# Performance work log

Measured on AMD Instinct MI355X. Metric: run time of the kernel, lower is better.

Reference implementation:

```python
"""Hybrid decoder block: parallel RG-LRU + S5 token mixers with sigmoid-gated merge, post-LN DeepNorm residuals, squared-ReLU MLP.

Inputs: x (BATCH, SEQ, D_MODEL) float32 plus per-layer parameters stacked on a leading DEPTH axis.
Output: (BATCH, SEQ, D_MODEL).

Per layer:
  z = x @ W_in, split into [rglru_x | rglru_gate | ssm_u | gate_A | gate_B]
  y_A = (RG-LRU(conv4(rglru_x)) * gelu(rglru_gate)) @ W_A
  y_B = GLU(gelu(S5(ssm_u)))                       -> D_MODEL
  x   = LN(alpha * x + (sigmoid(gate_A) * y_A + sigmoid(gate_B) * y_B) @ W_out)
  x   = LN(alpha * x + relu(x @ W_up + b_up)^2 @ W_down + b_down)
"""
import math
import jax, jax.numpy as jnp
from jax import lax

D_MODEL = 2048
BATCH = 2
SEQ = 8192
DEPTH = 1

D_RNN = D_MODEL
RG_HEADS = 16
RG_HEAD_DIM = D_RNN // RG_HEADS
CONV_WIDTH = 4
RG_C = 8.0
D_SSM = D_MODEL // 2
SSM_GROUP = 16
SSM_GROUPS = D_SSM // SSM_GROUP
SSM_STATE = 64
D_FF = 4 * D_MODEL
D_IN = 2 * D_RNN + D_SSM + 2 * D_MODEL
LN_EPS = 1e-5


def _layernorm(x, g, b):
    xf = x.astype(jnp.float32)
    mu = jnp.mean(xf, axis=-1, keepdims=True)
    var = jnp.mean(jnp.square(xf - mu), axis=-1, keepdims=True)
    y = (xf - mu) * lax.rsqrt(var + LN_EPS)
    return (y * g.astype(jnp.float32) + b.astype(jnp.float32)).astype(x.dtype)


def _real_linear_scan(a, b):
    def combine(c1, c2):
        a1, b1 = c1
        a2, b2 = c2
        return a1 * a2, a2 * b1 + b2
    _, h = lax.associative_scan(combine, (a, b), axis=1)
    return h


def _complex_linear_scan(a_re, a_im, b_re, b_im):
    def combine(c1, c2):
        a1r, a1i, b1r, b1i = c1
        a2r, a2i, b2r, b2i = c2
        ar = a2r * a1r - a2i * a1i
        ai = a2r * a1i + a2i * a1r
        br = a2r * b1r - a2i * b1i + b2r
        bi = a2r * b1i + a2i * b1r + b2i
        return ar, ai, br, bi
    _, _, h_re, h_im = lax.associative_scan(combine, (a_re, a_im, b_re, b_im), axis=1)
    return h_re, h_im


def _causal_depthwise_conv(x, w, bias):
    c = x.shape[-1]
    y = lax.conv_general_dilated(
        x, w[:, None, :].astype(x.dtype), window_strides=(1,),
        padding=[(CONV_WIDTH - 1, 0)], dimension_numbers=("NWC", "WIO", "NWC"),
        feature_group_count=c)
    return y + bias


def _rglru_branch(xr, gate, conv_w, conv_b, wa, ba, wx, bx, lam, w_a_out):
    bsz, s, _ = xr.shape
    xc = _causal_depthwise_conv(xr, conv_w, conv_b)
    xh = xc.reshape(bsz, s, RG_HEADS, RG_HEAD_DIM)
    r = jax.nn.sigmoid(jnp.einsum("bshi,hij->bshj", xh, wa) + ba).reshape(bsz, s, D_RNN)
    i = jax.nn.sigmoid(jnp.einsum("bshi,hij->bshj", xh, wx) + bx).reshape(bsz, s, D_RNN)
    log_a = (-RG_C * r.astype(jnp.float32)) * jax.nn.softplus(-lam.astype(jnp.float32))
    a = jnp.exp(log_a)
    mult = jnp.sqrt(-jnp.expm1(2.0 * log_a))
    b = mult * (i.astype(jnp.float32) * xc.astype(jnp.float32))
    h = _real_linear_scan(a, b).astype(xr.dtype)
    return (h * jax.nn.gelu(gate)) @ w_a_out


def _s5_branch(u, a_re, a_im, log_dt, b_re, b_im, c_re, c_im, d, glu_w, glu_v):
    bsz, s, _ = u.shape
    uf = u.astype(jnp.float32).reshape(bsz, s, SSM_GROUPS, SSM_GROUP)
    dt = jnp.exp(log_dt.astype(jnp.float32))[:, None]
    lr = jnp.minimum(a_re.astype(jnp.float32), -1e-4)
    li = a_im.astype(jnp.float32)
    mag = jnp.exp(lr * dt)
    lbr = mag * jnp.cos(li * dt)
    lbi = mag * jnp.sin(li * dt)
    zr, zi = lbr - 1.0, lbi
    den = lr * lr + li * li
    fr = (zr * lr + zi * li) / den
    fi = (zi * lr - zr * li) / den
    br32, bi32 = b_re.astype(jnp.float32), b_im.astype(jnp.float32)
    bbr = fr[..., None] * br32 - fi[..., None] * bi32
    bbi = fr[..., None] * bi32 + fi[..., None] * br32
    bu_re = jnp.einsum("bsgh,gph->bsgp", uf, bbr)
    bu_im = jnp.einsum("bsgh,gph->bsgp", uf, bbi)
    shp = (1, s, SSM_GROUPS, SSM_STATE)
    h_re, h_im = _complex_linear_scan(jnp.broadcast_to(lbr, shp), jnp.broadcast_to(lbi, shp),
                                      bu_re, bu_im)
    y = (jnp.einsum("bsgp,ghp->bsgh", h_re, c_re.astype(jnp.float32))
         - jnp.einsum("bsgp,ghp->bsgh", h_im, c_im.astype(jnp.float32))
         + d.astype(jnp.float32) * uf)
    y = jax.nn.gelu(y.reshape(bsz, s, D_SSM)).astype(u.dtype)
    return (y @ glu_w) * jax.nn.sigmoid(y @ glu_v)


def setup_inputs(seed: int = 0) -> dict:
    key = jax.random.key(seed)
    ks = jax.random.split(key, 32)
    L = DEPTH
    beta = (8.0 * DEPTH) ** -0.25

    def nrm(k, shape, scale):
        return jax.random.normal(k, shape, jnp.float32) * scale

    x = nrm(ks[0], (BATCH, SEQ, D_MODEL), 1.0)
    w_in = nrm(ks[1], (L, D_MODEL, D_IN), D_MODEL ** -0.5)
    conv_w = nrm(ks[2], (L, CONV_WIDTH, D_RNN), CONV_WIDTH ** -0.5)
    conv_b = nrm(ks[3], (L, D_RNN), 0.01)
    rg_wa = nrm(ks[4], (L, RG_HEADS, RG_HEAD_DIM, RG_HEAD_DIM), RG_HEAD_DIM ** -0.5)
    rg_ba = nrm(ks[5], (L, RG_HEADS, RG_HEAD_DIM), 0.01)
    rg_wx = nrm(ks[6], (L, RG_HEADS, RG_HEAD_DIM, RG_HEAD_DIM), RG_HEAD_DIM ** -0.5)
    rg_bx = nrm(ks[7], (L, RG_HEADS, RG_HEAD_DIM), 0.01)
    a_c = jax.random.uniform(ks[8], (L, D_RNN), jnp.float32, 0.9, 0.999)
    a0 = a_c ** (1.0 / RG_C)
    rg_lambda = jnp.log(a0) - jnp.log1p(-a0)
    w_a_out = nrm(ks[9], (L, D_RNN, D_MODEL), D_RNN ** -0.5)
    n = jnp.arange(SSM_STATE, dtype=jnp.float32)
    ssm_a_re = -0.5 + nrm(ks[10], (L, SSM_GROUPS, SSM_STATE), 0.01)
    ssm_a_im = math.pi * n + nrm(ks[11], (L, SSM_GROUPS, SSM_STATE), 0.01)
    ssm_log_dt = jax.random.uniform(ks[12], (L, SSM_GROUPS), jnp.float32,
                                    math.log(1e-3), math.log(1e-1))
    ssm_b_re = nrm(ks[13], (L, SSM_GROUPS, SSM_STATE, SSM_GROUP), (2.0 * SSM_GROUP) ** -0.5)
    ssm_b_im = nrm(ks[14], (L, SSM_GROUPS, SSM_STATE, SSM_GROUP), (2.0 * SSM_GROUP) ** -0.5)
    ssm_c_re = nrm(ks[15], (L, SSM_GROUPS, SSM_GROUP, SSM_STATE), (0.5 * SSM_STATE) ** -0.5)
    ssm_c_im = nrm(ks[16], (L, SSM_GROUPS, SSM_GROUP, SSM_STATE), (0.5 * SSM_STATE) ** -0.5)
    ssm_d = nrm(ks[17], (L, SSM_GROUPS, SSM_GROUP), 1.0)
    glu_w = nrm(ks[18], (L, D_SSM, D_MODEL), D_SSM ** -0.5)
    glu_v = nrm(ks[19], (L, D_SSM, D_MODEL), D_SSM ** -0.5)
    w_out = nrm(ks[20], (L, D_MODEL, D_MODEL), beta * D_MODEL ** -0.5)
    ln1_g = 1.0 + nrm(ks[21], (L, D_MODEL), 0.02)
    ln1_b = nrm(ks[22], (L, D_MODEL), 0.02)
    mlp_w_up = nrm(ks[23], (L, D_MODEL, D_FF), beta * D_MODEL ** -0.5)
    mlp_b_up = nrm(ks[24], (L, D_FF), 0.01)
    mlp_w_down = nrm(ks[25], (L, D_FF, D_MODEL), beta * D_FF ** -0.5)
    mlp_b_down = nrm(ks[26], (L, D_MODEL), 0.01)
    ln2_g = 1.0 + nrm(ks[27], (L, D_MODEL), 0.02)
    ln2_b = nrm(ks[28], (L, D_MODEL), 0.02)
    return {"x": x, "w_in": w_in, "conv_w": conv_w, "conv_b": conv_b,
            "rg_wa": rg_wa, "rg_ba": rg_ba, "rg_wx": rg_wx, "rg_bx": rg_bx,
            "rg_lambda": rg_lambda, "w_a_out": w_a_out,
            "ssm_a_re": ssm_a_re, "ssm_a_im": ssm_a_im, "ssm_log_dt": ssm_log_dt,
            "ssm_b_re": ssm_b_re, "ssm_b_im": ssm_b_im, "ssm_c_re": ssm_c_re,
            "ssm_c_im": ssm_c_im, "ssm_d": ssm_d, "glu_w": glu_w, "glu_v": glu_v,
            "w_out": w_out, "ln1_g": ln1_g, "ln1_b": ln1_b,
            "mlp_w_up": mlp_w_up, "mlp_b_up": mlp_b_up, "mlp_w_down": mlp_w_down,
            "mlp_b_down": mlp_b_down, "ln2_g": ln2_g, "ln2_b": ln2_b}


def reference(x, w_in, conv_w, conv_b, rg_wa, rg_ba, rg_wx, rg_bx, rg_lambda, w_a_out,
              ssm_a_re, ssm_a_im, ssm_log_dt, ssm_b_re, ssm_b_im, ssm_c_re, ssm_c_im,
              ssm_d, glu_w, glu_v, w_out, ln1_g, ln1_b, mlp_w_up, mlp_b_up,
              mlp_w_down, mlp_b_down, ln2_g, ln2_b):
    alpha = (2.0 * DEPTH) ** 0.25
    splits = [D_RNN, 2 * D_RNN, 2 * D_RNN + D_SSM, 2 * D_RNN + D_SSM + D_MODEL]
    for l in range(DEPTH):
        z = x @ w_in[l]
        xr, gate_r, u_s, g_a, g_b = jnp.split(z, splits, axis=-1)
        y_a = _rglru_branch(xr, gate_r, conv_w[l], conv_b[l], rg_wa[l], rg_ba[l],
                            rg_wx[l], rg_bx[l], rg_lambda[l], w_a_out[l])
        y_b = _s5_branch(u_s, ssm_a_re[l], ssm_a_im[l], ssm_log_dt[l], ssm_b_re[l],
                         ssm_b_im[l], ssm_c_re[l], ssm_c_im[l], ssm_d[l], glu_w[l], glu_v[l])
        mix = jax.nn.sigmoid(g_a) * y_a + jax.nn.sigmoid(g_b) * y_b
        x = _layernorm(alpha * x + mix @ w_out[l], ln1_g[l], ln1_b[l])
        h = jnp.square(jax.nn.relu(x @ mlp_w_up[l] + mlp_b_up[l])) @ mlp_w_down[l] + mlp_b_down[l]
        x = _layernorm(alpha * x + h, ln2_g[l], ln2_b[l])
    return x
```

## Files before the change

### kernel.hip

```cpp
#include <hip/hip_runtime.h>
#include <hip/hip_cooperative_groups.h>
#include <cstdio>
#include <cstdint>

typedef unsigned short bf16_t;
constexpr int NB = 2, SEQ = 8192, M = NB * SEQ, D = 2048, HEADS = 16, HD = 128, DSSM = 1024, NG = 64, GS = 16, NP = 64, DFF = 8192, DIN = 9216;
constexpr int O_XR = 0, O_GR = 2048, O_U = 4096, O_GA = 5120, O_GB = 7168;
constexpr float ALPHA = 1.189207115002721f;
constexpr float LN_EPS = 1e-5f;
enum { I_X = 0, I_WIN, I_CONVW, I_CONVB, I_WA, I_BA, I_WX, I_BX, I_LAM, I_WAOUT, I_ARE, I_AIM, I_LOGDT, I_BRE, I_BIM, I_CRE, I_CIM, I_SD, I_GLUW, I_GLUV, I_WOUT,
       I_LN1G, I_LN1B, I_WUP, I_BUP, I_WDOWN, I_BDOWN, I_LN2G, I_LN2B, N_IN };

constexpr size_t MiB = 1u << 20;
constexpr size_t WS_CTL = 0;
constexpr size_t WS_S5LAM = 1 * MiB;
constexpr size_t WS_S5BBR = WS_S5LAM + 64 * 1024;
constexpr size_t WS_S5BBI = WS_S5BBR + 256 * 1024;
constexpr size_t WS_WIN = 2 * MiB;
constexpr size_t WS_WA = WS_WIN + 36 * MiB;
constexpr size_t WS_WGLU = WS_WA + 8 * MiB;
constexpr size_t WS_WOUT = WS_WGLU + 8 * MiB;
constexpr size_t WS_WUP = WS_WOUT + 8 * MiB;
constexpr size_t WS_WDOWN = WS_WUP + 32 * MiB;
constexpr size_t WS_X1B = WS_WDOWN + 32 * MiB;
// ... 365 lines not shown
#pragma unroll
            for (int m = 0; m < 4; ++m)
#pragma unroll
                for (int n = 0; n < 2; ++n) acc[a][b][m][n] = (f32x4){0.f, 0.f, 0.f, 0.f};
    bf16x8 At[4][2], B0[2][2], B1[2][2];
    const char* cA = (const char*)g.A + (size_t)cur.pm * tstepA; const char* cB = (const char*)g.Bt + (size_t)cur.pn * tstepB;
    S.a_ready(cur);
    PG8_STAGE(PG8_SB(0, 0), cB, voffB); PG8_STAGE(PG8_SB(0, 1), cB + hstepB, voffB); PG8_STAGE(PG8_SA(0, 0), cA, voffA); PG8_STAGE(PG8_SA(0, 1), cA + hstepA, voffA);
    if (wr == 1) PG8_BAR;
    PG8_WAIT_V(2); PG8_BAR;
    PG8_STAGE(PG8_SB(1, 0), cB + kstep, voffB); PG8_STAGE(PG8_SA(1, 0), cA + kstep, voffA); PG8_STAGE(PG8_SB(1, 1), cB + hstepB + kstep, voffB);
    PG8_WAIT_V(6); PG8_BAR;
    for (;;) {
        const bool has_next = S.next(ui + 1, nxt);
        const char* nA = has_next ? (const char*)g.A + (size_t)nxt.pm * tstepA : cA; const char* nB = has_next ? (const char*)g.Bt + (size_t)nxt.pn * tstepB : cB;
        for (int t = 0; t < nt; t += 2) {
            const bool last = (t == nt - 2);
            const char* a1 = cA + (size_t)(t + 1) * kstep;
            const char* a2 = last ? nA : cA + (size_t)(t + 2) * kstep; const char* b2 = last ? nB : cB + (size_t)(t + 2) * kstep;
            const char* a3 = a2 + kstep; const char* b3 = b2 + kstep;
            if (last && has_next) S.a_ready(nxt);
            PG8_LDB(B0, 0, 0); PG8_LDB(B1, 0, 1); PG8_SCHED; PG8_LDA(At, 0, 0); PG8_STAGE(PG8_SA(1, 1), a1 + hstepA, voffA);
            PG8_WAIT_V(8); PG8_WAIT_L(0); PG8_BAR; PG8_MMA(0, 0, At, B0); PG8_MMA(0, 1, At, B1); PG8_BAR; PG8_SCHED;
            PG8_LDA(At, 0, 1); PG8_STAGE(PG8_SB(0, 0), b2, voffB); PG8_STAGE(PG8_SB(0, 1), b2 + hstepB, voffB); PG8_STAGE(PG8_SA(0, 0), a2, voffA);
            PG8_WAIT_V(8); PG8_WAIT_L(0); PG8_BAR; PG8_MMA(1, 0, At, B0); PG8_MMA(1, 1, At, B1); PG8_BAR; PG8_SCHED;
            PG8_LDB(B0, 1, 0); PG8_LDB(B1, 1, 1); PG8_SCHED; PG8_LDA(At, 1, 0); PG8_STAGE(PG8_SA(0, 1), a2 + hstepA, voffA);
            PG8_WAIT_V(8); PG8_WAIT_L(0); PG8_BAR; PG8_MMA(0, 0, At, B0); PG8_MMA(0, 1, At, B1); PG8_BAR; PG8_SCHED;
            PG8_LDA(At, 1, 1); PG8_STAGE(PG8_SB(1, 0), b3, voffB); PG8_STAGE(PG8_SB(1, 1), b3 + hstepB, voffB); PG8_STAGE(PG8_SA(1, 0), a3, voffA);
            PG8_WAIT_V(8); PG8_WAIT_L(0); PG8_BAR; PG8_MMA(1, 0, At, B0); PG8_MMA(1, 1, At, B1); PG8_BAR; PG8_SCHED;
        }
        if constexpr (ALIGN_EPI) { if (wr == 0) PG8_BAR; }
        E(acc, cur, wr, wc, fr, fq); S.done(cur);
        if (!has_next) break;
#pragma unroll
        for (int a = 0; a < 2; ++a)
#pragma unroll
            for (int b = 0; b < 2; ++b)
#pragma unroll
                for (int m = 0; m < 4; ++m)
#pragma unroll
                    for (int n = 0; n < 2; ++n) acc[a][b][m][n] = (f32x4){0.f, 0.f, 0.f, 0.f};
        cur = nxt; cA = nA; cB = nB; ++ui;
        if constexpr (ALIGN_EPI) { if (wr == 1) PG8_BAR; }
    }
    PG8_WAIT_V(0);
    if constexpr (!ALIGN_EPI) { if (wr == 0) PG8_BAR; }
    PG8_BAR;
#undef PG8_SA
#undef PG8_SB
#undef PG8_STAGE
#undef PG8_LDA
#undef PG8_LDB
#undef PG8_MMA
#undef PG8_WAIT_V
#undef PG8_WAIT_L
#undef PG8_BAR
#undef PG8_SCHED
}
}

namespace scan {
#define SLAS __attribute__((address_space(3)))
typedef short bf16x8 __attribute__((ext_vector_type(8)));
typedef float f32x16 __attribute__((ext_vector_type(16)));
typedef float f32x4 __attribute__((ext_vector_type(4)));
typedef unsigned u32x4 __attribute__((ext_vector_type(4)));
typedef unsigned u32x2 __attribute__((ext_vector_type(2)));
typedef __bf16 bf16x2v __attribute__((ext_vector_type(2)));
typedef float f32x2v __attribute__((ext_vector_type(2)));
#define MFMA32(a, b, c) __builtin_amdgcn_mfma_f32_32x32x16_bf16((a), (b), (c), 0, 0, 0)
__device__ __forceinline__ unsigned pk2c(float a, float b) { f32x2v f = {a, b}; bf16x2v r = __builtin_convertvector(f, bf16x2v); return __builtin_bit_cast(unsigned, r); }
__device__ __forceinline__ bf16x8 pack8(float a0, float a1, float a2, float a3, float a4, float a5, float a6, float a7) {
    u32x4 p; p.x = pk2c(a0, a1); p.y = pk2c(a2, a3); p.z = pk2c(a4, a5); p.w = pk2c(a6, a7); return __builtin_bit_cast(bf16x8, p); }
__device__ __forceinline__ int crow(int i, int hf) { return (i & 3) + 8 * (i >> 2) + 4 * hf; }
__device__ __forceinline__ float sigm(float x) { return __builtin_amdgcn_rcpf(1.f + __expf(-x)); }
__device__ __forceinline__ float gelu_t(float x) { const float u = 1.5957691216057308f * (x + 0.044715f * x * x * x); return x * sigm(u); }

constexpr int RG_NC = 32, RG_L = SEQ / RG_NC, RG_STEPS = RG_L / 16, RG_NS = NB * RG_NC;
constexpr int S5_NC = 256, S5_L = SEQ / S5_NC, S5_NS = NB * S5_NC, S5_UNITS = (S5_NS / 32) * NG;
constexpr size_t WS_RGP = WS_X1B, WS_RGS = WS_RGP + 512 * 1024, WS_RGH = WS_RGS + 512 * 1024;
constexpr size_t WS_S5S = WS_X1B + 2 * MiB, WS_S5H = WS_S5S + 16 * MiB;
static_assert(WS_S5H + 16 * MiB <= WS_Z, "scan scratch fits the X1B region");
constexpr int RG_HB_LDS = 51200;

__device__ __forceinline__ void rglru_pack_weights(const float* __restrict__ wa, const float* __restrict__ wx, bf16_t* RGW, int idx) {
    const int lane = idx & 63, ks = (idx >> 6) & 7, gate = (idx >> 9) & 1, w4 = (idx >> 10) & 3, hd = idx >> 12;
    const float* p = (gate ? wx : wa) + (size_t)hd * HD * HD + (size_t)(16 * ks + 8 * (lane >> 5)) * HD + w4 * 32 + (lane & 31);
    ((bf16x8*)RGW)[idx] = pack8(p[0], p[HD], p[2 * HD], p[3 * HD], p[4 * HD], p[5 * HD], p[6 * HD], p[7 * HD]);
}
template <bool PASS_B>
__device__ __forceinline__ void rglru_pass(SLAS unsigned char* lds, bf16_t* Z, const float* __restrict__ conv_w, const float* __restrict__ conv_b, const bf16_t* __restrict__ RGW, const float* __restrict__ ba,
                                           const float* __restrict__ bxp, const float* __restrict__ lam, float* RGP, float* RGS, const float* RGH, int bx, int G) {
    const int tid = threadIdx.x, lane = tid & 63, wave = __builtin_amdgcn_readfirstlane(tid >> 6), hb = wave >> 2, w4 = wave & 3, t4 = tid & 255;
    const int col = lane & 31, hf = lane >> 5;
    SLAS unsigned char* base = lds + hb * RG_HB_LDS;
    for (int ub = bx; ub < 256; ub += G) {
        const int unit = 2 * ub + hb, hd = unit & 15, sp = unit >> 4;
        const int cs = t4 >> 7, cch = t4 & 127, s_conv = 2 * sp + cs, chc = hd * HD + cch;
        const int cconv = s_conv % RG_NC;
        const bf16_t* zx = Z + (size_t)((s_conv / RG_NC) * SEQ + cconv * RG_L) * DIN + O_XR + chc;
        const float cw0 = conv_w[0 * D + chc], cw1 = conv_w[1 * D + chc], cw2 = conv_w[2 * D + chc], cw3 = conv_w[3 * D + chc], cb = conv_b[chc];
        float x1 = 0.f, x2 = 0.f, x3 = 0.f;
        if (cconv > 0) { x1 = bf2f(zx[-(ptrdiff_t)DIN]); x2 = bf2f(zx[-2 * (ptrdiff_t)DIN]); x3 = bf2f(zx[-3 * (ptrdiff_t)DIN]); }
        const int s_scan = 2 * sp + hf, ch = hd * HD + w4 * 32 + col;
        bf16_t* zg = Z + (size_t)((s_scan / RG_NC) * SEQ + (s_scan % RG_NC) * RG_L) * DIN + O_GR + ch;
        const float bav = ba[ch], bxv = bxp[ch], lac = -8.f * log1pf(expf(-lam[ch]));
        bf16x8 Br[8], Bi[8];
        {
            const bf16x8* wf = (const bf16x8*)RGW + (size_t)((hd * 4 + w4) * 2) * 8 * 64 + lane;
#pragma unroll
            for (int ks = 0; ks < 8; ++ks) { Br[ks] = wf[ks * 64]; Bi[ks] = wf[(8 + ks) * 64]; }
        }
        float h = PASS_B ? RGH[(size_t)s_scan * D + ch] : 0.f, P = 1.f;
        bf16_t cur[16];
#pragma unroll
        for (int k = 0; k < 16; ++k) cur[k] = zx[(size_t)k * DIN];
        for (int step = 0; step < RG_STEPS; ++step) {
            const int pb = step & 1;
            SLAS bf16_t* At = (SLAS bf16_t*)(base + pb * 8704); SLAS float* Ft = (SLAS float*)(base + 17408 + pb * 16896);
            bf16_t gg[16];
            if (PASS_B) {
#pragma unroll
                for (int i = 0; i < 16; ++i) gg[i] = zg[(size_t)(16 * step + i) * DIN];
            }
#pragma unroll
            for (int k = 0; k < 16; ++k) {
                const float x0 = bf2f(cur[k]);
                const float xc = cw0 * x3 + cw1 * x2 + cw2 * x1 + cw3 * x0 + cb;
                x3 = x2; x2 = x1; x1 = x0;
                const int row = (k & 3) + 8 * (k >> 2) + 4 * cs;
                At[row * 136 + cch] = (bf16_t)(pk2c(xc, 0.f) & 0xffffu); Ft[row * 132 + cch] = xc;
            }
            if (step + 1 < RG_STEPS) {
#pragma unroll
                for (int k = 0; k < 16; ++k) cur[k] = zx[(size_t)(16 * (step + 1) + k) * DIN];
            }
            __syncthreads();
            f32x16 accR, accI;
#pragma unroll
            for (int i = 0; i < 16; ++i) { accR[i] = 0.f; accI[i] = 0.f; }
#pragma unroll
            for (int ks = 0; ks < 8; ++ks) { const bf16x8 af = *(const SLAS bf16x8*)(At + col * 136 + 16 * ks + 8 * hf);
                accR = MFMA32(af, Br[ks], accR); accI = MFMA32(af, Bi[ks], accI); }
#pragma unroll
            for (int i = 0; i < 16; ++i) {
                const float xc = Ft[crow(i, hf) * 132 + w4 * 32 + col];
                const float r = sigm(accR[i] + bav), ig = sigm(accI[i] + bxv);
                const float la = r * lac, av = __expf(la), x = 2.f * la;
                const float m2 = -x * (1.f + x * (0.5f + x * (0.16666667f + x * (0.041666668f + x * (0.008333334f + x * 0.0013888889f)))));
                const float bb = __builtin_amdgcn_sqrtf(m2) * (ig * xc);
                h = av * h + bb;
                if (PASS_B) zg[(size_t)(16 * step + i) * DIN] = (bf16_t)(pk2c(h * bf2f(gg[i]), 0.f) & 0xffffu);
                else P *= av;
                if ((i & 3) == 3) __builtin_amdgcn_sched_barrier(0);
            }
        }
        if (!PASS_B) { RGP[(size_t)s_scan * D + ch] = P; RGS[(size_t)s_scan * D + ch] = h; }
        __syncthreads();
    }
}
__device__ __forceinline__ void rglru_carry(const float* RGP, const float* RGS, float* RGH, int idx) {
    const int b = idx / D, ch = idx % D; float H = 0.f;
#pragma unroll 8
    for (int c = 0; c < RG_NC; ++c) { const size_t o = (size_t)(b * RG_NC + c) * D + ch; RGH[o] = H; H = RGP[o] * H + RGS[o]; }
}

__device__ __forceinline__ size_t s5_idx(int g, int T, int row, int s) { return ((size_t)(g * 128 + (T >> 1) * 64 + (T & 1) * 32 + row)) * S5_NS + s; }
template <bool PASS_B>
__device__ __forceinline__ void s5_pass(bf16_t* Z, const float2* __restrict__ lamtab, const float* __restrict__ bbr, const float* __restrict__ bbi, const float* __restrict__ c_re, const float* __restrict__ c_im,
                                        const float* __restrict__ dd, float* S5S, const float* S5H, SLAS f32x2v* ltab  , int gw, int NGW, int lane) {
    const int col = lane & 31, hf = lane >> 5;
    for (int unit = gw; unit < S5_UNITS; unit += NGW) {
        const int g = unit & (NG - 1), sset = unit / NG;
        const int s = sset * 32 + col, b = s / S5_NC, c = s % S5_NC;
        bf16_t* zu = Z + ((size_t)b * SEQ + (size_t)c * S5_L) * DIN + O_U + g * GS;
        bf16x8 Ab[4];
#pragma unroll
        for (int T = 0; T < 4; ++T) { const float* src = ((T >> 1) ? bbi : bbr) + (size_t)(g * NP + 32 * (T & 1) + col) * GS + 8 * hf;
            Ab[T] = pack8(src[0], src[1], src[2], src[3], src[4], src[5], src[6], src[7]); }
        { const int e_hf = lane >> 5, e_tp = (lane >> 4) & 1, e_i = lane & 15; const float2 lv = lamtab[g * NP + 32 * e_tp + crow(e_i, e_hf)]; f32x2v lw = {lv.x, lv.y}; ltab[lane] = lw; }
        f32x16 h[4];
#pragma unroll
        for (int T = 0; T < 4; ++T)
#pragma unroll
            for (int i = 0; i < 16; ++i) h[T][i] = PASS_B ? S5H[s5_idx(g, T, crow(i, hf), s)] : 0.f;
        bf16x8 Ac[4][2], Adh, Adl;
        if (PASS_B) {
            const int hp = col & 15; const bool live = col < 16;
#pragma unroll
            for (int T = 0; T < 4; ++T)
#pragma unroll
                for (int sk = 0; sk < 2; ++sk) { float v[8];
#pragma unroll
                    for (int j = 0; j < 8; ++j) { const int p = 32 * (T & 1) + 16 * sk + 8 * (j >> 2) + 4 * hf + (j & 3);
                        const float cv = (T < 2) ? c_re[(size_t)(g * GS + hp) * NP + p] : -c_im[(size_t)(g * GS + hp) * NP + p]; v[j] = live ? cv : 0.f; }
                    Ac[T][sk] = pack8(v[0], v[1], v[2], v[3], v[4], v[5], v[6], v[7]); }
            const float dv = dd[g * GS + hp]; const float dhi = __uint_as_float(pk2c(dv, 0.f) << 16), dlo = dv - dhi;
            float vh[8], vl[8];
#pragma unroll
            for (int j = 0; j < 8; ++j) { const bool on = live && (hp == 8 * hf + j); vh[j] = on ? dhi : 0.f; vl[j] = on ? dlo : 0.f; }
            Adh = pack8(vh[0], vh[1], vh[2], vh[3], vh[4], vh[5], vh[6], vh[7]); Adl = pack8(vl[0], vl[1], vl[2], vl[3], vl[4], vl[5], vl[6], vl[7]);
        }
        bf16x8 u = *(const bf16x8*)(zu + 8 * hf);
        for (int step = 0; step < S5_L; ++step) {
            bf16x8 un = u;
            if (step + 1 < S5_L) un = *(const bf16x8*)(zu + (size_t)(step + 1) * DIN + 8 * hf);
            asm volatile("" ::: "memory");
#pragma unroll
            for (int tp = 0; tp < 2; ++tp) { f32x16 tr, ti;
#pragma unroll
                for (int i = 0; i < 16; i += 2) { const f32x4 l2 = *(const SLAS f32x4*)(ltab + (hf * 2 + tp) * 16 + i);
                    tr[i] = l2[0] * h[tp][i] - l2[1] * h[tp + 2][i]; ti[i] = l2[0] * h[tp + 2][i] + l2[1] * h[tp][i];
                    tr[i + 1] = l2[2] * h[tp][i + 1] - l2[3] * h[tp + 2][i + 1]; ti[i + 1] = l2[2] * h[tp + 2][i + 1] + l2[3] * h[tp][i + 1]; }
                h[tp] = MFMA32(Ab[tp], u, tr); h[tp + 2] = MFMA32(Ab[tp + 2], u, ti);
                __builtin_amdgcn_sched_barrier(0); }
            if (PASS_B) {
                f32x16 y;
#pragma unroll
                for (int i = 0; i < 16; ++i) y[i] = 0.f;
                y = MFMA32(Adh, u, y); y = MFMA32(Adl, u, y);
#pragma unroll
                for (int T = 0; T < 4; ++T)
#pragma unroll
                    for (int sk = 0; sk < 2; ++sk) { const bf16x8 xb = pack8(h[T][8 * sk], h[T][8 * sk + 1], h[T][8 * sk + 2], h[T][8 * sk + 3], h[T][8 * sk + 4], h[T][8 * sk + 5], h[T][8 * sk + 6], h[T][8 * sk + 7]);
                        y = MFMA32(Ac[T][sk], xb, y); }
                u32x2 o0, o1; o0.x = pk2c(gelu_t(y[0]), gelu_t(y[1])); o0.y = pk2c(gelu_t(y[2]), gelu_t(y[3])); o1.x = pk2c(gelu_t(y[4]), gelu_t(y[5])); o1.y = pk2c(gelu_t(y[6]), gelu_t(y[7]));
                bf16_t* zo = zu + (size_t)step * DIN + 4 * hf;
                *(u32x2*)zo = o0; *(u32x2*)(zo + 8) = o1;
            }
            u = un;
        }
        if (!PASS_B) {
#pragma unroll
            for (int T = 0; T < 4; ++T)
#pragma unroll
                for (int i = 0; i < 16; ++i) S5S[s5_idx(g, T, crow(i, hf), s)] = h[T][i];
        }
    }
}
__device__ __forceinline__ void s5_carry(const float2* __restrict__ lamtab, const float* S5S, float* S5H, int idx) {
    const int b = idx / (NG * NP), gp = idx % (NG * NP), g = gp / NP, p = gp % NP;
    float2 L = lamtab[gp];
#pragma unroll
    for (int k = 0; k < 5; ++k) { const float nr = L.x * L.x - L.y * L.y, ni = 2.f * L.x * L.y; L.x = nr; L.y = ni; }
    static_assert(S5_L == 32, "lambda^L by 5 squarings");
    const size_t ore = ((size_t)(g * 128 + p)) * S5_NS + (size_t)b * S5_NC, oim = ore + (size_t)64 * S5_NS;
    const f32x4* sre = (const f32x4*)(S5S + ore); const f32x4* sim = (const f32x4*)(S5S + oim);
    f32x4* hre = (f32x4*)(S5H + ore); f32x4* him = (f32x4*)(S5H + oim);
    float Hr = 0.f, Hi = 0.f;
#pragma unroll 4
    for (int c4 = 0; c4 < S5_NC / 4; ++c4) {
        const f32x4 vr = sre[c4], vi = sim[c4]; f32x4 orr, oi;
#pragma unroll
        for (int j = 0; j < 4; ++j) { orr[j] = Hr; oi[j] = Hi; const float nr = L.x * Hr - L.y * Hi + vr[j], ni = L.x * Hi + L.y * Hr + vi[j]; Hr = nr; Hi = ni; }
        hre[c4] = orr; him[c4] = oi;
    }
}
}

namespace cg = cooperative_groups;
#define LAS __attribute__((address_space(3)))
constexpr int NWAVES = 8, NTHREADS = NWAVES * 64;
constexpr int LDS_BYTES = 147456;
typedef float f32x4 __attribute__((ext_vector_type(4)));
typedef unsigned u32x4 __attribute__((ext_vector_type(4)));
typedef unsigned u32x2 __attribute__((ext_vector_type(2)));
struct Args { const float* in[N_IN]; float* out; unsigned char* ws; int ph_lo, ph_hi; };
static_assert(sizeof(Args) == (N_IN + 2) * 8 + 8, "Args has no padding");

__device__ __forceinline__ unsigned pk2(float lo, float hi) { return pg8::cvt_pk_bf16(lo, hi); }
__device__ __forceinline__ int rowmap(int mode, int n) { return mode == 0 ? n : ((n >> 7) * 256 + (mode == 2 ? 128 : 0) + (n & 127)); }
__device__ __forceinline__ void p0_transpose_item(const float* __restrict__ W, int K, int N, bf16_t* __restrict__ WT, int mode, LAS float* scr, int item, int lane) {
    const int nblk = N / 32, kb = item / nblk, nb = item % nblk, k0 = 64 * kb, n0 = 32 * nb;
#pragma unroll 8
    for (int i = 0; i < 32; ++i) { const int kk = 2 * i + (lane >> 5); scr[kk * 33 + (lane & 31)] = W[(size_t)(k0 + kk) * N + n0 + (lane & 31)]; }
    asm volatile("s_waitcnt lgkmcnt(0)" ::: "memory");
    const int c = lane & 7, rbase = rowmap(mode, n0);
#pragma unroll
    for (int j = 0; j < 4; ++j) { const int n = (lane >> 3) + 8 * j; const LAS float* s = scr + (8 * c) * 33 + n;
        u32x4 o; o.x = pk2(s[0 * 33], s[1 * 33]); o.y = pk2(s[2 * 33], s[3 * 33]); o.z = pk2(s[4 * 33], s[5 * 33]); o.w = pk2(s[6 * 33], s[7 * 33]);
        *(u32x4*)(WT + (size_t)(rbase + n) * K + k0 + 8 * c) = o; }
    asm volatile("s_waitcnt lgkmcnt(0)" ::: "memory");
}
__device__ __forceinline__ float wave_sum(float v) {
#pragma unroll
    for (int o = 1; o < 64; o <<= 1) v += __shfl_xor(v, o);
    return v;
}
__device__ __forceinline__ void ln_row(float* xrow, const float* __restrict__ g, const float* __restrict__ bt, bf16_t* orow, int lane) {
    f32x4* xr = (f32x4*)xrow + lane;
    f32x4 v[8]; float s = 0.f;
#pragma unroll
    for (int j = 0; j < 8; ++j) { v[j] = xr[64 * j]; s += (v[j].x + v[j].y) + (v[j].z + v[j].w); }
    const float mean = wave_sum(s) * (1.f / D); float s2 = 0.f;
#pragma unroll
    for (int j = 0; j < 8; ++j) { v[j] = v[j] - mean; s2 += (v[j].x * v[j].x + v[j].y * v[j].y) + (v[j].z * v[j].z + v[j].w * v[j].w); }
    const float rstd = rsqrtf(wave_sum(s2) * (1.f / D) + LN_EPS);
#pragma unroll
    for (int j = 0; j < 8; ++j) { const f32x4 gv = *((const f32x4*)g + lane + 64 * j), bv = *((const f32x4*)bt + lane + 64 * j);
        const f32x4 y = v[j] * rstd * gv + bv; xr[64 * j] = y;
        if (orow) { u32x2 w; w.x = pk2(y.x, y.y); w.y = pk2(y.z, y.w); *((u32x2*)orow + lane + 64 * j) = w; } }
}

__global__ void __launch_bounds__(NTHREADS, 2) mk_fwd(Args a) {
    extern __shared__ __attribute__((aligned(16))) unsigned char lds_raw[];
    LAS unsigned char* lds = (LAS unsigned char*)lds_raw;
    cg::grid_group grid = cg::this_grid();
    const int tid = threadIdx.x, lane = tid & 63, wave = __builtin_amdgcn_readfirstlane(tid >> 6);
    const int G = gridDim.x, bx = blockIdx.x;
    const int gw = bx * NWAVES + wave, NGW = G * NWAVES;
    unsigned char* ws = a.ws;
    bf16_t *Wt_in = (bf16_t*)(ws + WS_WIN), *Wt_a = (bf16_t*)(ws + WS_WA), *Wt_glu = (bf16_t*)(ws + WS_WGLU), *Wt_out = (bf16_t*)(ws + WS_WOUT), *Wt_up = (bf16_t*)(ws + WS_WUP), *Wt_down = (bf16_t*)(ws + WS_WDOWN);
    bf16_t *X1B = (bf16_t*)(ws + WS_X1B), *Z = (bf16_t*)(ws + WS_Z), *HMID = (bf16_t*)(ws + WS_Z), *XB = (bf16_t*)a.out;
    const int lo = a.ph_lo, hi = a.ph_hi;
#define IN(k) (lo <= (k) && (k) < hi)
#define SEAM(k) do { if (IN(k) && IN((k) + 1)) grid.sync(); } while (0)

    if (IN(0)) {
        LAS float* scr = (LAS float*)(lds + wave * 16384);
        constexpr int I_IN = (D / 64) * (DIN / 32), I_A = (D / 64) * (D / 32), I_GL = (DSSM / 64) * (D / 32), I_UP = (D / 64) * (DFF / 32), I_DN = (DFF / 64) * (D / 32);
        constexpr int NITEMS = I_IN + 2 * I_A + 2 * I_GL + I_UP + I_DN;
        for (int it = gw; it < NITEMS; it += NGW) {
            int r = it;
            if (r < I_IN) { p0_transpose_item(a.in[I_WIN], D, DIN, Wt_in, 0, scr, r, lane); continue; } r -= I_IN;
            if (r < I_A) { p0_transpose_item(a.in[I_WAOUT], D, D, Wt_a, 0, scr, r, lane); continue; } r -= I_A;
            if (r < I_GL) { p0_transpose_item(a.in[I_GLUW], DSSM, D, Wt_glu, 1, scr, r, lane); continue; } r -= I_GL;
            if (r < I_GL) { p0_transpose_item(a.in[I_GLUV], DSSM, D, Wt_glu, 2, scr, r, lane); continue; } r -= I_GL;
            if (r < I_A) { p0_transpose_item(a.in[I_WOUT], D, D, Wt_out, 0, scr, r, lane); continue; } r -= I_A;
            if (r < I_UP) { p0_transpose_item(a.in[I_WUP], D, DFF, Wt_up, 0, scr, r, lane); continue; } r -= I_UP;
            p0_transpose_item(a.in[I_WDOWN], DFF, D, Wt_down, 0, scr, r, lane);
        }
        {
            const float* x = a.in[I_X]; const size_t n8 = (size_t)M * D / 8;
            for (size_t i = (size_t)bx * NTHREADS + tid; i < n8; i += (size_t)G * NTHREADS) {
                const f32x4 v0 = *((const f32x4*)x + 2 * i), v1 = *((const f32x4*)x + 2 * i + 1);
                u32x4 w; w.x = pk2(v0.x, v0.y); w.y = pk2(v0.z, v0.w); w.z = pk2(v1.x, v1.y); w.w = pk2(v1.z, v1.w);
                *((u32x4*)XB + i) = w; }
        }
        for (int idx = bx * NTHREADS + tid; idx < 16 * 4 * 2 * 8 * 64; idx += G * NTHREADS) scan::rglru_pack_weights(a.in[I_WA], a.in[I_WX], (bf16_t*)(ws + WS_RGW), idx);
        {
            const int idx = bx * NTHREADS + tid;
            if (idx < NG * NP) {
                float2* lam = (float2*)(ws + WS_S5LAM); float* bbr = (float*)(ws + WS_S5BBR); float* bbi = (float*)(ws + WS_S5BBI);
                const int g = idx / NP;
                const double dt = exp((double)a.in[I_LOGDT][g]);
                const double lr = fmin((double)a.in[I_ARE][idx], -1e-4), li = (double)a.in[I_AIM][idx];
                const double mag = exp(lr * dt), lbr = mag * cos(li * dt), lbi = mag * sin(li * dt);
                const double zr = lbr - 1.0, zi = lbi, den = lr * lr + li * li;
                const double fr = (zr * lr + zi * li) / den, fi = (zi * lr - zr * li) / den;
                lam[idx] = make_float2((float)lbr, (float)lbi);
                for (int h = 0; h < GS; ++h) { const double br = a.in[I_BRE][idx * GS + h], bi = a.in[I_BIM][idx * GS + h];
                    bbr[idx * GS + h] = (float)(fr * br - fi * bi); bbi[idx * GS + h] = (float)(fr * bi + fi * br); }
            }
        }
        __syncthreads();
    }
    SEAM(0);
    if (IN(1)) { pg8::Gemm g{XB, D, Wt_in, D, M, DIN, D}; pg8::StaticOrder S; S.init(M, DIN, G, bx); pg8::gemm_phase(lds, g, S, pg8::EpiZ{Z}); }
    SEAM(1);
    {
        const float2* lamtab = (const float2*)(ws + WS_S5LAM); const float* bbr = (const float*)(ws + WS_S5BBR); const float* bbi = (const float*)(ws + WS_S5BBI);
        const bf16_t* RGW = (const bf16_t*)(ws + WS_RGW); float *RGP = (float*)(ws + scan::WS_RGP), *RGS = (float*)(ws + scan::WS_RGS), *RGH = (float*)(ws + scan::WS_RGH), *S5S = (float*)(ws + scan::WS_S5S), *S5H = (float*)(ws + scan::WS_S5H);
        if (IN(2)) {
            scan::rglru_pass<false>(lds, Z, a.in[I_CONVW], a.in[I_CONVB], RGW, a.in[I_BA], a.in[I_BX], a.in[I_LAM], RGP, RGS, RGH, bx, G);
            scan::s5_pass<false>(Z, lamtab, bbr, bbi, a.in[I_CRE], a.in[I_CIM], a.in[I_SD], S5S, S5H, (LAS scan::f32x2v*)(lds + 114688 + wave * 512), gw, NGW, lane);
        }
        SEAM(2);
        if (IN(3)) {
            if (tid < 48) for (int idx = bx * 48 + tid; idx < NB * NG * NP + NB * D; idx += G * 48) {
                if (idx < NB * NG * NP) scan::s5_carry(lamtab, S5S, S5H, idx); else scan::rglru_carry(RGP, RGS, RGH, idx - NB * NG * NP); }
        }
        SEAM(3);
        if (IN(4)) {
            scan::rglru_pass<true>(lds, Z, a.in[I_CONVW], a.in[I_CONVB], RGW, a.in[I_BA], a.in[I_BX], a.in[I_LAM], RGP, RGS, RGH, bx, G);
            scan::s5_pass<true>(Z, lamtab, bbr, bbi, a.in[I_CRE], a.in[I_CIM], a.in[I_SD], S5S, S5H, (LAS scan::f32x2v*)(lds + 114688 + wave * 512), gw, NGW, lane);
        }
        SEAM(4);
    }
    if (IN(5)) { pg8::Gemm g{Z + O_U, DIN, Wt_glu, DSSM, M, 2 * D, DSSM}; pg8::StaticOrder S; S.init(M, 2 * D, G, bx); pg8::gemm_phase(lds, g, S, pg8::EpiGlu{Z}); }
    SEAM(5);
    if (IN(6)) { pg8::Gemm g{Z + O_GR, DIN, Wt_a, D, M, D, D}; pg8::StaticOrder S; S.init(M, D, G, bx); pg8::gemm_phase(lds, g, S, pg8::EpiMix{Z}); }
    SEAM(6);
    if (IN(7)) { pg8::Gemm g{Z + O_GA, DIN, Wt_out, D, M, D, D}; pg8::StaticOrder S; S.init(M, D, G, bx); pg8::gemm_phase(lds, g, S, pg8::EpiR1{a.in[I_X], a.out}); }
    SEAM(7);
    if (IN(8)) { for (int m = gw; m < M; m += NGW) ln_row(a.out + (size_t)m * D, a.in[I_LN1G], a.in[I_LN1B], X1B + (size_t)m * D, lane); }
    SEAM(8);
    if (IN(9)) { pg8::Gemm g{X1B, D, Wt_up, D, M, DFF, D}; pg8::StaticOrder S; S.init(M, DFF, G, bx); pg8::gemm_phase(lds, g, S, pg8::EpiUp{HMID, a.in[I_BUP]}); }
    SEAM(9);
    if (IN(10)) { pg8::Gemm g{HMID, DFF, Wt_down, DFF, M, D, DFF}; pg8::StaticOrder S; S.init(M, D, G, bx); pg8::gemm_phase(lds, g, S, pg8::EpiR2{a.out, a.in[I_BDOWN]}); }
    SEAM(10);
    if (IN(11)) { for (int m = gw; m < M; m += NGW) ln_row(a.out + (size_t)m * D, a.in[I_LN2G], a.in[I_LN2B], nullptr, lane); }
#undef IN
#undef SEAM
}

#ifndef MK_SCAN_NAIVE
#define MK_SCAN_NAIVE 0
#endif
static hipError_t launch_mk(Args& a, int lo, int hi, int grid, hipStream_t stream) {
    a.ph_lo = lo; a.ph_hi = hi; void* args[] = {&a};
    return hipLaunchCooperativeKernel((const void*)mk_fwd, dim3(grid), dim3(NTHREADS), args, LDS_BYTES, stream);
}
extern "C" void kernel_launch(void* const* d_in, const int* in_sizes, int n_in, void* d_out, int out_size, void* d_ws, size_t ws_size, hipStream_t stream) {
    static int grid = 0;
    if (grid == 0) {
        if (n_in != N_IN || out_size != M * D || ws_size < WS_END) { fprintf(stderr, "kernel_launch: unexpected shapes (n_in %d out %d ws %zu)\n", n_in, out_size, ws_size); grid = -1; return; }
        int dev = 0, cus = 0, per_cu = 0;
        if (hipGetDevice(&dev) != hipSuccess || hipDeviceGetAttribute(&cus, hipDeviceAttributeMultiprocessorCount, dev) != hipSuccess) { grid = -1; return; }
        if (hipFuncSetAttribute((const void*)mk_fwd, hipFuncAttributeMaxDynamicSharedMemorySize, LDS_BYTES) != hipSuccess) { fprintf(stderr, "kernel_launch: hipFuncSetAttribute failed\n"); grid = -1; return; }
        if (hipOccupancyMaxActiveBlocksPerMultiprocessor(&per_cu, (const void*)mk_fwd, NTHREADS, LDS_BYTES) != hipSuccess || per_cu < 1) { fprintf(stderr, "kernel_launch: occupancy query says %d\n", per_cu); grid = -1; return; }
        grid = cus;
#if MK_SCAN_NAIVE
        (void)hipFuncSetAttribute((const void*)nv::k_rglru, hipFuncAttributeMaxDynamicSharedMemorySize, (2 * HD * HD + HD) * 4);
#endif
    }
    if (grid < 0) return;
    Args a{};
    for (int i = 0; i < N_IN; ++i) a.in[i] = (const float*)d_in[i];
    a.out = (float*)d_out; a.ws = (unsigned char*)d_ws;
    hipError_t e;
#if MK_SCAN_NAIVE
    unsigned char* ws = (unsigned char*)d_ws; bf16_t* Z = (bf16_t*)(ws + WS_Z);
    e = launch_mk(a, 0, 2, grid, stream);
    nv::k_rglru<<<NB * HEADS, 128, (2 * HD * HD + HD) * 4, stream>>>(Z, a.in[I_CONVW], a.in[I_CONVB], a.in[I_WA], a.in[I_BA], a.in[I_WX], a.in[I_BX], a.in[I_LAM]);
    nv::k_s5<<<NB * NG, 64, 0, stream>>>(Z, (const float2*)(ws + WS_S5LAM), (const float*)(ws + WS_S5BBR), (const float*)(ws + WS_S5BBI), a.in[I_CRE], a.in[I_CIM], a.in[I_SD]);
    if (e == hipSuccess) e = launch_mk(a, 5, 12, grid, stream);
#else
    e = launch_mk(a, 0, 12, grid, stream);
#endif
    if (e != hipSuccess) fprintf(stderr, "kernel_launch: cooperative launch failed: %s (grid %d)\n", hipGetErrorString(e), grid);
}
```

Measured before the change: 2.572 ms.

## Replace cooperative grid syncs with hierarchical per-XCD atomic barrier between phases

```diff
diff --git a/kernel.hip b/kernel.hip
--- a/kernel.hip
+++ b/kernel.hip
@@ -691,6 +691,68 @@
         if (orow) { u32x2 w; w.x = pk2(y.x, y.y); w.y = pk2(y.z, y.w); *((u32x2*)orow + lane + 64 * j) = w; } }
 }
 
+
+#define XB_TMO      128
+#define XB_XCNT(j)  (256  + 64 * (j))
+#define XB_XSUB(j)  (1280 + 64 * (j))
+#define XB_XGEN(j)  (2304 + 64 * (j))
+#define XB_TOP      3328
+#define XB_TOPGEN   3392
+#define XCD_BAR_WORDS 3456
+#define XB_SPIN_CAP (1u << 18)
+__device__ __forceinline__ unsigned xb_ld(unsigned* p)              { return __hip_atomic_load(p, __ATOMIC_RELAXED, __HIP_MEMORY_SCOPE_AGENT); }
+__device__ __forceinline__ unsigned xb_add(unsigned* p, unsigned v) { return __hip_atomic_fetch_add(p, v, __ATOMIC_RELAXED, __HIP_MEMORY_SCOPE_AGENT); }
+__device__ __forceinline__ unsigned xb_xcc_id() { return (unsigned)__builtin_amdgcn_s_getreg((3 << 11) | 20) & 0xFu; }
+#define XB_SPIN(cond, bar) do { unsigned _sp = 0; while (cond) { __builtin_amdgcn_s_sleep(1); \
+    if ((++_sp & 255u) == 0u) { if (xb_ld(&(bar)[XB_TMO])) break; if (_sp > XB_SPIN_CAP) { atomicAdd(&(bar)[XB_TMO], 1u); break; } } } } while (0)
+struct XcdBarrier { unsigned* bar; unsigned x; volatile LAS unsigned* st; };
+__device__ __forceinline__ XcdBarrier xcd_barrier_post(unsigned* bar, volatile LAS unsigned* st) {
+    XcdBarrier b; b.bar = bar; b.x = xb_xcc_id(); b.st = st;
+    if (threadIdx.x == 0) (void)xb_add(&bar[XB_XCNT(b.x)], 1u);
+    return b;
+}
+__device__ __forceinline__ void xcd_barrier_complete(unsigned* bar, unsigned x, unsigned& nloc, unsigned& nx) {
+    const unsigned G = gridDim.x * gridDim.y * gridDim.z;
+    unsigned sum, cnt, mine, sp = 0u;
+    for (;;) {
+        sum = 0u; cnt = 0u; mine = 0u;
+#pragma unroll
+        for (unsigned j = 0; j < 16; ++j) { const unsigned c = xb_ld(&bar[XB_XCNT(j)]); sum += c; cnt += (c > 0u) ? 1u : 0u; mine = (j == x) ? c : mine; }
+        if (sum == G) break;
+        __builtin_amdgcn_s_sleep(1);
+        if ((++sp & 255u) == 0u) { if (xb_ld(&bar[XB_TMO])) break; if (sp > XB_SPIN_CAP) { atomicAdd(&bar[XB_TMO], 1u); break; } }
+    }
+    nloc = mine > 0u ? mine : 1u; nx = cnt > 0u ? cnt : 1u;
+}
+__device__ __forceinline__ void xcd_barrier(const XcdBarrier& b) {
+    asm volatile("s_waitcnt vmcnt(0)" ::: "memory");
+    __syncthreads();
+    if (threadIdx.x == 0) {
+        unsigned* bar = b.bar;
+        __builtin_amdgcn_s_waitcnt(0);
+        unsigned nloc = b.st[0], nx = b.st[1];
+        if (nloc == 0u) { xcd_barrier_complete(bar, b.x, nloc, nx); b.st[0] = nloc; b.st[1] = nx; }
+        const unsigned old = xb_add(&bar[XB_XSUB(b.x)], 1u);
+        const unsigned gen = old / nloc;
+        if (old + 1u == (gen + 1u) * nloc) {
+            __builtin_amdgcn_fence(__ATOMIC_RELEASE, "agent");
+            asm volatile("s_waitcnt vmcnt(0)" ::: "memory");
+            const unsigned og = xb_add(&bar[XB_TOP], 1u);
+            const unsigned tg = og / nx;
+            if (og + 1u == (tg + 1u) * nx) xb_add(&bar[XB_TOPGEN], 1u);
+            else XB_SPIN(xb_ld(&bar[XB_TOPGEN]) == tg, bar);
+            __builtin_amdgcn_fence(__ATOMIC_ACQUIRE, "agent");
+            xb_add(&bar[XB_XGEN(b.x)], 1u);
+            asm volatile("s_waitcnt vmcnt(0)" ::: "memory");
+        } else {
+            XB_SPIN(xb_ld(&bar[XB_XGEN(b.x)]) == gen, bar);
+            __builtin_amdgcn_fence(__ATOMIC_ACQUIRE, "agent");
+            asm volatile("s_waitcnt vmcnt(0)" ::: "memory");
+        }
+    }
+    __syncthreads();
+}
+
 __global__ void __launch_bounds__(NTHREADS, 2) mk_fwd(Args a) {
     extern __shared__ __attribute__((aligned(16))) unsigned char lds_raw[];
     LAS unsigned char* lds = (LAS unsigned char*)lds_raw;
@@ -703,7 +765,14 @@
     bf16_t *X1B = (bf16_t*)(ws + WS_X1B), *Z = (bf16_t*)(ws + WS_Z), *HMID = (bf16_t*)(ws + WS_Z), *XB = (bf16_t*)a.out;
     const int lo = a.ph_lo, hi = a.ph_hi;
 #define IN(k) (lo <= (k) && (k) < hi)
-#define SEAM(k) do { if (IN(k) && IN((k) + 1)) grid.sync(); } while (0)
+    volatile LAS unsigned* MISC = (volatile LAS unsigned*)(lds + LDS_BYTES - 64);
+    if (tid < 16) MISC[tid] = 0u;
+    __syncthreads();
+    XcdBarrier xbar = xcd_barrier_post((unsigned*)(ws + WS_CTL), MISC);
+#ifndef MK_CG_SEAMS
+#define MK_CG_SEAMS 1
+#endif
+#define SEAM(k) do { if (IN(k) && IN((k) + 1)) { if ((k) < MK_CG_SEAMS) grid.sync(); else xcd_barrier(xbar); } } while (0)
 
     if (IN(0)) {
         LAS float* scr = (LAS float*)(lds + wave * 16384);
@@ -808,6 +877,7 @@
     for (int i = 0; i < N_IN; ++i) a.in[i] = (const float*)d_in[i];
     a.out = (float*)d_out; a.ws = (unsigned char*)d_ws;
     hipError_t e;
+    if (hipMemsetAsync((char*)d_ws + WS_CTL, 0, 16384, stream) != hipSuccess) { fprintf(stderr, "kernel_launch: memset of the barrier words failed\n"); return; }
 #if MK_SCAN_NAIVE
     unsigned char* ws = (unsigned char*)d_ws; bf16_t* Z = (bf16_t*)(ws + WS_Z);
     e = launch_mk(a, 0, 2, grid, stream);
```

Result: faster. 2.352 ms (-8.5%).
